# Optimization experiments

Measured on AMD Instinct MI355X. Metric: run time of the kernel, lower is better.

The kernel has to match this reference:

```python
"""Hybrid YOCO-style decoder trunk: RG-LRU layers (self-decoder) followed by forgetting-attention layers (cross-decoder).

Inputs:  x (BATCH, SEQ, D_MODEL) float32 residual stream, mem (BATCH, 256, D_MODEL) float32 memory tokens, plus weights.
Output:  (BATCH, SEQ, D_MODEL).
Layers 0..N_A-1 (mixer A): RMSNorm -> one combined projection [lru-x | lru-gate | mem-query] -> causal conv4 + RG-LRU (gelu gated)
  in parallel with 4-head memory cross-attention -> concat -> one output projection -> residual; RMSNorm -> PEER -> residual.
After the last A layer (including its PEER): one shared K / V / forget-gate projection of the stream (QK-normed keys,
  cumulative log forget gates), reused by every B layer.
Layers N_A..DEPTH-1 (mixer B): RMSNorm -> one combined projection [fox-query | mem-query] -> causal forgetting attention
  against the shared K/V in 128-query blocks, in parallel with memory cross-attention -> concat -> one output projection
  -> residual; RMSNorm -> PEER -> residual.
"""
import jax, jax.numpy as jnp
from jax import lax

D_MODEL = 2048
BATCH = 4
SEQ = 4096
DEPTH = 2

HEAD_DIM = 128
MIX_WIDTH = D_MODEL
MEM_WIDTH = D_MODEL // 4
N_MEM_HEADS = MEM_WIDTH // HEAD_DIM
N_MEM = 256
LRU_WIDTH = MIX_WIDTH - MEM_WIDTH
N_LRU_BLOCKS = LRU_WIDTH // HEAD_DIM
FOX_WIDTH = MIX_WIDTH - MEM_WIDTH
N_FOX_HEADS = FOX_WIDTH // HEAD_DIM
CONV_WIDTH = 4
LRU_C = 8.0
BLOCK_Q = 128
PEER_HEADS = 8
N_KEYS = 128
N_EXPERTS = N_KEYS * N_KEYS
PEER_TOPK = 16
D_QUERY = 256
PEER_HALF = D_QUERY // 2
PEER_CHUNK = 128
N_A_LAYERS = (DEPTH + 1) // 2
N_B_LAYERS = DEPTH // 2
RMS_EPS = 1e-6


def rmsnorm(x, g):
    xf = x.astype(jnp.float32)
    y = xf * lax.rsqrt(jnp.mean(xf * xf, axis=-1, keepdims=True) + RMS_EPS)
    return (y * g.astype(jnp.float32)).astype(x.dtype)


def causal_conv(x, w, b):
    c = x.shape[-1]
    y = lax.conv_general_dilated(x, w[:, None, :], window_strides=(1,), padding=((CONV_WIDTH - 1, 0),),
                                 dimension_numbers=('NWC', 'WIO', 'NWC'), feature_group_count=c)
    return y + b


def rg_lru(x, gate_w, gate_b, lam):
    b_, s_, c_ = x.shape
    xb = x.reshape(b_, s_, N_LRU_BLOCKS, HEAD_DIM)
    gates = (jnp.einsum('bsnc,ncg->bsng', xb, gate_w) + gate_b).astype(jnp.float32)
    r = jax.nn.sigmoid(gates[..., :HEAD_DIM]).reshape(b_, s_, c_)
    i = jax.nn.sigmoid(gates[..., HEAD_DIM:]).reshape(b_, s_, c_)
    log_a = -LRU_C * r * jax.nn.softplus(-lam.astype(jnp.float32))
    a = jnp.exp(log_a)
    u = jnp.sqrt(-jnp.expm1(2.0 * log_a)) * (i * x.astype(jnp.float32))

    def combine(left, right):
        a1, b1 = left
        a2, b2 = right
        return a1 * a2, a2 * b1 + b2

    _, h = lax.associative_scan(combine, (a, u), axis=1)
    return h.astype(x.dtype)


def mem_attention(qm, mem_n, w_kv, q_g, k_g):
    b_, s_, _ = qm.shape
    kv = mem_n @ w_kv
    k = rmsnorm(kv[..., :MEM_WIDTH].reshape(b_, N_MEM, N_MEM_HEADS, HEAD_DIM), k_g)
    v = kv[..., MEM_WIDTH:].reshape(b_, N_MEM, N_MEM_HEADS, HEAD_DIM)
    q = rmsnorm(qm.reshape(b_, s_, N_MEM_HEADS, HEAD_DIM), q_g)
    s = jnp.einsum('bshd,bmhd->bhsm', q, k).astype(jnp.float32) * (HEAD_DIM ** -0.5)
    p = jax.nn.softmax(s, axis=-1)
    o = jnp.einsum('bhsm,bmhd->bshd', p.astype(v.dtype), v)
    return o.reshape(b_, s_, MEM_WIDTH)


def shared_kv(x, norm_g, w_kvf, b_f, k_g):
    b_, s_, _ = x.shape
    z = rmsnorm(x, norm_g) @ w_kvf
    k = rmsnorm(z[..., :FOX_WIDTH].reshape(b_, s_, N_FOX_HEADS, HEAD_DIM), k_g)
    v = z[..., FOX_WIDTH:2 * FOX_WIDTH].reshape(b_, s_, N_FOX_HEADS, HEAD_DIM)
    log_f = jax.nn.log_sigmoid((z[..., 2 * FOX_WIDTH:] + b_f).astype(jnp.float32))
    c = jnp.cumsum(log_f, axis=1).transpose(0, 2, 1)
    return k, v, c


def forgetting_attention(q, k, v, c):
    b_, s_, h_, d_ = q.shape
    n_blocks = s_ // BLOCK_Q
    qb = q.reshape(b_, n_blocks, BLOCK_Q, h_, d_).transpose(1, 0, 2, 3, 4)
    cb = c.reshape(b_, h_, n_blocks, BLOCK_Q).transpose(2, 0, 1, 3)
    key_pos = jnp.arange(s_)

    def one_block(args):
        qi, ci, blk = args
        s = jnp.einsum('bqhd,bkhd->bhqk', qi, k).astype(jnp.float32) * (HEAD_DIM ** -0.5)
        s = s + ci[..., :, None] - c[:, :, None, :]
        q_pos = blk * BLOCK_Q + jnp.arange(BLOCK_Q)
        mask = key_pos[None, :] <= q_pos[:, None]
        s = jnp.where(mask, s, -jnp.inf)
        p = jax.nn.softmax(s, axis=-1)
        return jnp.einsum('bhqk,bkhd->bqhd', p.astype(v.dtype), v)

    out = lax.map(one_block, (qb, cb, jnp.arange(n_blocks)))
    return out.transpose(1, 0, 2, 3, 4).reshape(b_, s_, h_ * d_)


def peer(h, w_q, subkeys, u, v):
    b_, s_, d_ = h.shape
    t_ = b_ * s_
    hf = h.reshape(t_, d_)
    q = (hf @ w_q).reshape(t_, PEER_HEADS, 2, PEER_HALF)
    scores = jnp.einsum('thpc,hpkc->thpk', q, subkeys).astype(jnp.float32)
    top_s, top_i = lax.top_k(scores, PEER_TOPK)
    cand_s = top_s[:, :, 0, :, None] + top_s[:, :, 1, None, :]
    cand_i = top_i[:, :, 0, :, None] * N_KEYS + top_i[:, :, 1, None, :]
    best_s, best_j = lax.top_k(cand_s.reshape(t_, PEER_HEADS, PEER_TOPK * PEER_TOPK), PEER_TOPK)
    idx = jnp.take_along_axis(cand_i.reshape(t_, PEER_HEADS, PEER_TOPK * PEER_TOPK), best_j, axis=-1)
    g = jax.nn.softmax(best_s, axis=-1).astype(h.dtype)
    n_sel = PEER_HEADS * PEER_TOPK
    n_chunks = t_ // PEER_CHUNK

    def one_chunk(args):
        xc, ic, gc = args
        act = jax.nn.gelu(jnp.einsum('ced,cd->ce', u[ic], xc))
        return jnp.einsum('ce,ced->cd', gc * act, v[ic])

    out = lax.map(one_chunk, (hf.reshape(n_chunks, PEER_CHUNK, d_),
                              idx.reshape(n_chunks, PEER_CHUNK, n_sel),
                              g.reshape(n_chunks, PEER_CHUNK, n_sel)))
    return out.reshape(b_, s_, d_)


def setup_inputs(seed: int = 0) -> dict:
    key = jax.random.key(seed)
    ks = jax.random.split(key, 32)
    f32 = jnp.float32
    nrm = lambda k, shape, scale: jax.random.normal(k, shape, f32) * scale
    gain = lambda k, shape: 1.0 + 0.02 * jax.random.normal(k, shape, f32)
    a0 = jax.random.uniform(ks[8], (N_A_LAYERS, LRU_WIDTH), f32, 0.9, 0.999) ** (1.0 / LRU_C)
    return {
        "x": nrm(ks[0], (BATCH, SEQ, D_MODEL), 1.0),
        "mem": nrm(ks[1], (BATCH, N_MEM, D_MODEL), 1.0),
        "a_norm_g": gain(ks[2], (N_A_LAYERS, D_MODEL)),
        "a_w_in": nrm(ks[3], (N_A_LAYERS, D_MODEL, 2 * LRU_WIDTH + MEM_WIDTH), D_MODEL ** -0.5),
        "a_conv_w": nrm(ks[4], (N_A_LAYERS, CONV_WIDTH, LRU_WIDTH), CONV_WIDTH ** -0.5),
        "a_conv_b": nrm(ks[5], (N_A_LAYERS, LRU_WIDTH), 0.02),
        "a_gate_w": nrm(ks[6], (N_A_LAYERS, N_LRU_BLOCKS, HEAD_DIM, 2 * HEAD_DIM), HEAD_DIM ** -0.5),
        "a_gate_b": nrm(ks[7], (N_A_LAYERS, N_LRU_BLOCKS, 2 * HEAD_DIM), 0.02),
        "a_lambda": jnp.log(a0) - jnp.log1p(-a0),
        "a_w_out": nrm(ks[9], (N_A_LAYERS, MIX_WIDTH, D_MODEL), MIX_WIDTH ** -0.5),
        "s_norm_g": gain(ks[10], (D_MODEL,)),
        "s_w_kvf": nrm(ks[11], (D_MODEL, 2 * FOX_WIDTH + N_FOX_HEADS), D_MODEL ** -0.5),
        "s_b_f": 2.0 + 0.5 * jax.random.normal(ks[12], (N_FOX_HEADS,), f32),
        "s_k_norm_g": gain(ks[13], (HEAD_DIM,)),
        "b_norm_g": gain(ks[14], (N_B_LAYERS, D_MODEL)),
        "b_w_in": nrm(ks[15], (N_B_LAYERS, D_MODEL, FOX_WIDTH + MEM_WIDTH), D_MODEL ** -0.5),
        "b_q_norm_g": gain(ks[16], (N_B_LAYERS, HEAD_DIM)),
        "b_w_out": nrm(ks[17], (N_B_LAYERS, MIX_WIDTH, D_MODEL), MIX_WIDTH ** -0.5),
        "m_norm_g": gain(ks[18], (DEPTH, D_MODEL)),
        "m_w_kv": nrm(ks[19], (DEPTH, D_MODEL, 2 * MEM_WIDTH), D_MODEL ** -0.5),
        "m_q_norm_g": gain(ks[20], (DEPTH, HEAD_DIM)),
        "m_k_norm_g": gain(ks[21], (DEPTH, HEAD_DIM)),
        "p_norm_g": gain(ks[22], (DEPTH, D_MODEL)),
        "p_w_q": nrm(ks[23], (DEPTH, D_MODEL, PEER_HEADS * D_QUERY), D_MODEL ** -0.5),
        "p_subkeys": nrm(ks[24], (DEPTH, PEER_HEADS, 2, N_KEYS, PEER_HALF), PEER_HALF ** -0.5),
        "p_u": nrm(ks[25], (DEPTH, N_EXPERTS, D_MODEL), D_MODEL ** -0.5),
        "p_v": nrm(ks[26], (DEPTH, N_EXPERTS, D_MODEL), (PEER_HEADS * PEER_TOPK) ** -0.5),
    }


def reference(x, mem, a_norm_g, a_w_in, a_conv_w, a_conv_b, a_gate_w, a_gate_b, a_lambda, a_w_out,
              s_norm_g, s_w_kvf, s_b_f, s_k_norm_g, b_norm_g, b_w_in, b_q_norm_g, b_w_out,
              m_norm_g, m_w_kv, m_q_norm_g, m_k_norm_g, p_norm_g, p_w_q, p_subkeys, p_u, p_v):
    b_, s_, _ = x.shape
    k_sh = v_sh = c_sh = None
    for layer in range(DEPTH):
        mem_n = rmsnorm(mem, m_norm_g[layer])
        if layer < N_A_LAYERS:
            i = layer
            z = rmsnorm(x, a_norm_g[i]) @ a_w_in[i]
            xb = causal_conv(z[..., :LRU_WIDTH], a_conv_w[i], a_conv_b[i])
            yb = z[..., LRU_WIDTH:2 * LRU_WIDTH]
            qm = z[..., 2 * LRU_WIDTH:]
            main = rg_lru(xb, a_gate_w[i], a_gate_b[i], a_lambda[i]) * jax.nn.gelu(yb)
            w_out = a_w_out[i]
        else:
            if layer == N_A_LAYERS:
                k_sh, v_sh, c_sh = shared_kv(x, s_norm_g, s_w_kvf, s_b_f, s_k_norm_g)
            j = layer - N_A_LAYERS
            z = rmsnorm(x, b_norm_g[j]) @ b_w_in[j]
            q = rmsnorm(z[..., :FOX_WIDTH].reshape(b_, s_, N_FOX_HEADS, HEAD_DIM), b_q_norm_g[j])
            qm = z[..., FOX_WIDTH:]
            main = forgetting_attention(q, k_sh, v_sh, c_sh)
            w_out = b_w_out[j]
        mo = mem_attention(qm, mem_n, m_w_kv[layer], m_q_norm_g[layer], m_k_norm_g[layer])
        x = x + jnp.concatenate([main, mo], axis=-1) @ w_out
        x = x + peer(rmsnorm(x, p_norm_g[layer]), p_w_q[layer], p_subkeys[layer], p_u[layer], p_v[layer])
    return x
```

## Files before the change

kernel.hip:

```cpp
#include <hip/hip_runtime.h>
#include <hip/hip_cooperative_groups.h>
#include <cstdio>
#include <cstdint>
namespace cg = cooperative_groups;

#define LAS __attribute__((address_space(3)))
#define GAS __attribute__((address_space(1)))
typedef unsigned short bf16_t;
typedef short bf16x8 __attribute__((ext_vector_type(8)));
typedef short s16x4 __attribute__((ext_vector_type(4)));
typedef float f32x4 __attribute__((ext_vector_type(4)));
typedef float f32x2 __attribute__((ext_vector_type(2)));
typedef float f32x16 __attribute__((ext_vector_type(16)));
typedef unsigned u32x4 __attribute__((ext_vector_type(4)));
typedef unsigned u32x2 __attribute__((ext_vector_type(2)));
typedef _Float16 h2 __attribute__((ext_vector_type(2)));

constexpr int NB = 4, SEQ = 4096, T = NB * SEQ, DM = 2048, LRU = 1536, MEMW = 512, NMEM = 256, NH = 12, HD = 128;
constexpr int NIN0 = 3584, NL1 = 5120, NEXP = 16384, NMROW = NB * NMEM;
constexpr float EPS = 1e-6f;
constexpr int NTHREADS = 512, NWAVES = 8;

constexpr size_t MiB = 1u << 20;
constexpr size_t O_CTL = 0;
// ... 225 lines not shown
        } else if (mode == EM_MKV) {
#pragma unroll
            for (int ai = 0; ai < 2; ++ai)
#pragma unroll
                for (int m = 0; m < 4; ++m) { const int row = row0 + ai * 128 + m * 16;
#pragma unroll
                    for (int bj = 0; bj < 2; ++bj) { const f32x4 v0 = acc[ai][bj][m][0], v1 = acc[ai][bj][m][1];
                        st8(o16 + (size_t)row * NL1 + u.pn * 256 + bj * 128 + cin, v0, v1);
                        if (u.pn < 2) { float s = sq8(v0, v1); s = xsum16(s); s = xsum32(s);
                            if (fq == 0) ssq[(size_t)row * 112 + (u.pn * 2 + bj) * 4 + wc] = s; } } }
        } else if (mode == EM_GATE) {
            const int ch = u.pn * 128 + cin;
            const GAS bf16_t* xc = (const GAS bf16_t*)(ws + O_XC); GAS _Float16* LA = (GAS _Float16*)(ws + O_AA); GAS _Float16* UH = (GAS _Float16*)(ws + O_UU);
            const GAS float* spl = (const GAS float*)(ws + O_SPL) + ch; const GAS float* gb = gate_b + u.pn * 256 + cin;
#pragma unroll
            for (int n = 0; n < 2; ++n) {
                const f32x4 sp = *(const GAS f32x4*)(spl + 4 * n), br = *(const GAS f32x4*)(gb + 4 * n), bi = *(const GAS f32x4*)(gb + 128 + 4 * n);
#pragma unroll
                for (int ai = 0; ai < 2; ++ai)
#pragma unroll
                    for (int m = 0; m < 4; ++m) { const int row = row0 + ai * 128 + m * 16;
                        const u32x2 xw = *(const GAS u32x2*)(xc + (size_t)row * LRU + ch + 4 * n);
                        const f32x4 xv = {bf_lo(xw.x), bf_hi(xw.x), bf_lo(xw.y), bf_hi(xw.y)};
                        float lav[4], uvv[4];
#pragma unroll
                        for (int j = 0; j < 4; ++j) { const float r = sigmoidf_(acc[ai][0][m][n][j] + br[j]), ig = sigmoidf_(acc[ai][1][m][n][j] + bi[j]);
                            const float la = -8.f * r * sp[j];
                            lav[j] = la; uvv[j] = __builtin_amdgcn_sqrtf(one_minus_exp(2.f * la)) * (ig * xv[j]); }
                        { const h2 l0 = {(_Float16)lav[0], (_Float16)lav[1]}, l1 = {(_Float16)lav[2], (_Float16)lav[3]}, u0 = {(_Float16)uvv[0], (_Float16)uvv[1]}, u1 = {(_Float16)uvv[2], (_Float16)uvv[3]};
                          *(GAS u32x2*)(LA + (size_t)row * LRU + ch + 4 * n) = (u32x2){__builtin_bit_cast(unsigned, l0), __builtin_bit_cast(unsigned, l1)};
                          *(GAS u32x2*)(UH + (size_t)row * LRU + ch + 4 * n) = (u32x2){__builtin_bit_cast(unsigned, u0), __builtin_bit_cast(unsigned, u1)}; } }
            }
        } else if (mode == EM_RES) {
            GAS bf16_t* xs = (GAS bf16_t*)(ws + O_XS16); GAS float* rowss = (GAS float*)(ws + O_ROWSS); GAS unsigned char* x4p = ws + O_X4; GAS float* sxa = (GAS float*)(ws + O_SX);
#pragma unroll
            for (int ai = 0; ai < 2; ++ai)
#pragma unroll
                for (int m = 0; m < 4; ++m) { const int row = row0 + ai * 128 + m * 16; float s = 0.f;
#pragma unroll
                    for (int bj = 0; bj < 2; ++bj) { const size_t off = (size_t)row * DM + u.pn * 256 + bj * 128 + cin;
                        f32x4 r0, r1;
                        if (resid) { r0 = *(const GAS f32x4*)(resid + off); r1 = *(const GAS f32x4*)(resid + off + 4); }
                        else { const u32x4 w = *(const GAS u32x4*)(xs + off); r0 = (f32x4){bf_lo(w.x), bf_hi(w.x), bf_lo(w.y), bf_hi(w.y)}; r1 = (f32x4){bf_lo(w.z), bf_hi(w.z), bf_lo(w.w), bf_hi(w.w)}; }
                        const f32x4 v0 = acc[ai][bj][m][0] + r0, v1 = acc[ai][bj][m][1] + r1;
                        st8(xs + off, v0, v1); s += sq8(v0, v1);
                        float am = fmaxf(fmaxf(fmaxf(fabsf(v0[0]), fabsf(v0[1])), fmaxf(fabsf(v0[2]), fabsf(v0[3]))), fmaxf(fmaxf(fabsf(v1[0]), fabsf(v1[1])), fmaxf(fabsf(v1[2]), fabsf(v1[3]))));
                        am = xmax16(am); am = xmax32(am);
                        const float sc = fmaxf(am, 1e-20f) * (1.f / 119.f), qs = __builtin_amdgcn_rcpf(sc);
                        unsigned hw = 0u, lw = 0u;
#pragma unroll
                        for (int k = 0; k < 8; ++k) { const int b = __float_as_int(fmaf(k < 4 ? v0[k & 3] : v1[k & 3], qs, 12582912.f));
                            lw |= (unsigned)(b & 15) << (4 * k); hw |= (unsigned)(((b + 8) >> 4) & 15) << (4 * k); }
                        *(GAS u32x2*)(x4p + ((size_t)row * 64 + u.pn * 8 + bj * 4 + wc) * 32 + fq * 8) = (u32x2){hw, lw};
                        if (fq == 0) sxa[(size_t)(u.pn * 8 + bj * 4 + wc) * T + row] = sc; }
                    s = xsum16(s); s = xsum32(s);
                    if (fq == 0) rowss[(size_t)row * 32 + u.pn * 4 + wc] = s; }
        } else if (mode == EM_PQ) {
            const GAS float* rowss = (const GAS float*)(ws + O_ROWSS);
#pragma unroll
            for (int ai = 0; ai < 2; ++ai)
#pragma unroll
                for (int m = 0; m < 4; ++m) { const int row = row0 + ai * 128 + m * 16;
                    const f32x4 p0 = *(const GAS f32x4*)(rowss + (size_t)row * 32 + fq * 8), p1 = *(const GAS f32x4*)(rowss + (size_t)row * 32 + fq * 8 + 4);
                    float s = (p0[0] + p0[1]) + (p0[2] + p0[3]) + (p1[0] + p1[1]) + (p1[2] + p1[3]); s = xsum16(s); s = xsum32(s);
                    const float r = rsqrtf(s * (1.f / DM) + EPS);
#pragma unroll
                    for (int bj = 0; bj < 2; ++bj) st8(o16 + (size_t)row * DM + u.pn * 256 + bj * 128 + cin, acc[ai][bj][m][0] * r, acc[ai][bj][m][1] * r); }
        } else {
            const GAS float* rsp = (const GAS float*)(ws + O_RSP); GAS bf16_t* zl1 = (GAS bf16_t*)(ws + O_ZL1); GAS float* ssl1 = (GAS float*)(ws + O_SSL1);
            const int slot0 = u.pn < 6 ? u.pn * 2 : (u.pn >= 12 ? 12 + (u.pn - 12) * 2 : -1);
#pragma unroll
            for (int ai = 0; ai < 2; ++ai)
#pragma unroll
                for (int m = 0; m < 4; ++m) { const int row = row0 + ai * 128 + m * 16;
                    const f32x4 q0 = *(const GAS f32x4*)(rsp + (size_t)row * 8), q1 = *(const GAS f32x4*)(rsp + (size_t)row * 8 + 4);
                    const float r = rsqrtf(((q0[0] + q0[1]) + (q0[2] + q0[3]) + (q1[0] + q1[1]) + (q1[2] + q1[3])) * (1.f / DM) + EPS);
#pragma unroll
                    for (int bj = 0; bj < 2; ++bj) { const f32x4 v0 = acc[ai][bj][m][0] * r, v1 = acc[ai][bj][m][1] * r;
                        st8(zl1 + (size_t)row * NL1 + u.pn * 256 + bj * 128 + cin, v0, v1);
                        if (slot0 >= 0) { float s = sq8(v0, v1); s = xsum16(s); s = xsum32(s);
                            if (fq == 0) ssl1[(size_t)row * 112 + (slot0 + bj) * 4 + wc] = s; } } }
        }
    }
};

namespace att {
constexpr float SCALE = 0.08838834764831845f;
// ... 293 lines not shown
__device__ __forceinline__ void transpose_item_fp8(const GAS float* W, int ldw, const GAS float* gain, GAS unsigned char* WT, int ldt, LAS float* scr, int nblk, int item, int lane) {
    const int kb = item / nblk, nb = item % nblk, k0 = 64 * kb, n0 = 32 * nb;
    float wv[32];
#pragma unroll
    for (int i = 0; i < 32; ++i) wv[i] = W[(size_t)(k0 + 2 * i + (lane >> 5)) * ldw + n0 + (lane & 31)];
#pragma unroll
    for (int i = 0; i < 32; ++i) wv[i] *= gain[k0 + 2 * i + (lane >> 5)] * 64.f;
#pragma unroll
    for (int i = 0; i < 32; ++i) scr[(2 * i + (lane >> 5)) * 33 + (lane & 31)] = wv[i];
    asm volatile("s_waitcnt lgkmcnt(0)" ::: "memory");
    const int c = lane & 3;
#pragma unroll
    for (int j = 0; j < 2; ++j) { const int n = (lane >> 2) + 16 * j; const LAS float* sp = scr + (16 * c) * 33 + n; u32x4 o;
#pragma unroll
        for (int w = 0; w < 4; ++w) { int pk = __builtin_amdgcn_cvt_pk_fp8_f32(sp[(4 * w) * 33], sp[(4 * w + 1) * 33], 0, false); pk = __builtin_amdgcn_cvt_pk_fp8_f32(sp[(4 * w + 2) * 33], sp[(4 * w + 3) * 33], pk, true); o[w] = (unsigned)pk; }
        *(GAS u32x4*)(WT + (size_t)(n0 + n) * ldt + k0 + 16 * c) = o; }
    asm volatile("s_waitcnt lgkmcnt(0)" ::: "memory");
}
struct CtRow { f32x4 v[8]; GAS unsigned char* dst; int row, which; };
__device__ __forceinline__ void ct_load(Frame& F, int layer, int it, CtRow& R) {
    R.which = it & 1; R.row = it >> 1;
    const GAS float* src = F.in(R.which ? I_PV : I_PU) + ((size_t)layer * NEXP + R.row) * DM + F.lane * 4;
    R.dst = F.ws + O_TAB + (size_t)(layer * 2 + R.which) * TAB_ONE;
#pragma unroll
    for (int c = 0; c < 8; ++c) R.v[c] = __builtin_nontemporal_load((const GAS f32x4*)(src + c * 256));
}
__device__ __forceinline__ void ct_proc(Frame& F, int layer, CtRow& R) {
    const GAS float* gn = F.in(I_PNORM) + layer * DM + F.lane * 4;
    _Float16 shv = (_Float16)0.f;
#pragma unroll
    for (int c = 0; c < 8; ++c) { f32x4 x = R.v[c]; if (!R.which) x = x * *(const GAS f32x4*)(gn + c * 256);
        float amax = fmaxf(fmaxf(fabsf(x[0]), fabsf(x[1])), fmaxf(fabsf(x[2]), fabsf(x[3])));
        amax = wave_max(amax);
        const _Float16 sh = (_Float16)fmaxf(amax * (R.which ? 1.f / 6.f : 1.f / 7.f), 1e-6f);
        const float qs = __builtin_amdgcn_rcpf((float)sh);
        unsigned pk;
        if (R.which) { pk = __builtin_amdgcn_cvt_scalef32_pk_fp4_f32(0u, x[0] * qs, x[1] * qs, 1.0f, 0); pk = __builtin_amdgcn_cvt_scalef32_pk_fp4_f32(pk, x[2] * qs, x[3] * qs, 1.0f, 1); }
        else { const int q0 = (int)fminf(fmaxf(rintf(x[0] * qs), -7.f), 7.f), q1 = (int)fminf(fmaxf(rintf(x[1] * qs), -7.f), 7.f), q2 = (int)fminf(fmaxf(rintf(x[2] * qs), -7.f), 7.f), q3 = (int)fminf(fmaxf(rintf(x[3] * qs), -7.f), 7.f);
               pk = (unsigned)(q0 & 15) | ((unsigned)(q1 & 15) << 4) | ((unsigned)(q2 & 15) << 8) | ((unsigned)(q3 & 15) << 12); }
        *(GAS unsigned short*)(R.dst + ((size_t)c * NEXP + R.row) * 128 + F.lane * 2) = (unsigned short)pk;
        shv = (F.lane == c) ? sh : shv; }
    if (F.lane < 8) *(GAS unsigned short*)(R.dst + TAB_NIB + ((size_t)R.row * 8 + F.lane) * 2) = __builtin_bit_cast(unsigned short, shv);
}
__device__ __forceinline__ void convert_tables(Frame& F, int layer, int ibeg, int iend, int wk, int nwk) {
    if (ibeg + wk >= iend) return;
    const int ilast = ibeg + wk + ((iend - 1 - ibeg - wk) / nwk) * nwk;
    CtRow A, B;
    ct_load(F, layer, ibeg + wk, A);
    for (int it = ibeg + wk; it < iend; it += 2 * nwk) {
        ct_load(F, layer, it + nwk <= ilast ? it + nwk : ilast, B);
        ct_proc(F, layer, A);
        ct_load(F, layer, it + 2 * nwk <= ilast ? it + 2 * nwk : ilast, A);
        if (it + nwk < iend) ct_proc(F, layer, B);
    }
}
__device__ __forceinline__ void norm_row_bf16(const GAS float* xrow, const GAS float* gain, GAS bf16_t* orow, int lane) {
    f32x4 v[8]; float s = 0.f;
#pragma unroll
    for (int j = 0; j < 8; ++j) { v[j] = *(const GAS f32x4*)(xrow + j * 256 + lane * 4); s += (v[j][0] * v[j][0] + v[j][1] * v[j][1]) + (v[j][2] * v[j][2] + v[j][3] * v[j][3]); }
    const float r = rsqrtf(wave_sum(s) * (1.f / DM) + EPS);
#pragma unroll
    for (int j = 0; j < 8; ++j) { f32x4 g = gain ? *(const GAS f32x4*)(gain + j * 256 + lane * 4) : (f32x4){1.f, 1.f, 1.f, 1.f};
        u32x2 o; o.x = cvtpk(v[j][0] * r * g[0], v[j][1] * r * g[1]); o.y = cvtpk(v[j][2] * r * g[2], v[j][3] * r * g[3]);
        *(GAS u32x2*)(orow + j * 256 + lane * 4) = o; }
}
__device__ __forceinline__ void step_prologue(Frame& F, LAS unsigned char* lds) {
    LAS float* scr = (LAS float*)(lds + F.wave * 16384);
    GAS unsigned char* ws = F.ws;
    constexpr int I0 = 32 * (NIN0 / 32), I1 = 32 * 64, I2 = 32 * 96, I3 = 32 * 64, I4 = 32 * 64, I5 = 32 * 64, I6 = 32 * 64, I7 = 32 * 32, I8 = 32 * 32, I9 = 12 * 16;
    constexpr int NITEMS = I0 + I1 + I2 + I3 + I4 + I5 + I6 + I7 + I8 + I9;
#define TR_DESC(D, it_) do { int r = (it_) < NITEMS ? (it_) : NITEMS - 1; int nblk; \
        if (r < I0) { D = {F.in(I_AWIN), F.in(I_ANORM), (GAS bf16_t*)(ws + O_WIN0), NIN0, DM, 0, 0, 0}; nblk = NIN0 / 32; } else { r -= I0; \
// ... 196 lines not shown
        subkey_top16(qrow, subk + (size_t)(h * 2 + 0) * 128 * 128, r32, hi, ta);
        subkey_top16(qrow + 128, subk + (size_t)(h * 2 + 1) * 128 * 128, r32, hi, tb16);
        float va[16], vb[16];
#pragma unroll
        for (int i = 0; i < 16; ++i) { va[i] = unord_f(ta[i] & ~127); vb[i] = unord_f(tb16[i] & ~127); scr[i] = 127 - (ta[i] & 127); scr[16 + i] = 127 - (tb16[i] & 127); }
        int c2[64]; int n = 0;
#pragma unroll
        for (int i = 0; i < 16; ++i)
#pragma unroll
            for (int j = 0; j < 16; ++j) if ((i + 1) * (j + 1) <= 16) { c2[n] = (ord_i(va[i] + vb[j]) & ~255) | (255 - (i * 16 + j)); ++n; }
#pragma unroll
        for (int i = 50; i < 64; ++i) c2[i] = (int)0x80000000;
        top16_of_64(c2);
        asm volatile("s_waitcnt lgkmcnt(0)" ::: "memory");
        float sv[16], ex[16]; int ev[16]; float Z = 0.f;
#pragma unroll
        for (int r = 0; r < 16; ++r) { const int flat = 255 - (c2[r] & 255); sv[r] = unord_f(c2[r] & ~255); ev[r] = scr[flat >> 4] * 128 + scr[16 + (flat & 15)]; }
#pragma unroll
        for (int r = 0; r < 16; ++r) { ex[r] = fast_exp(sv[r] - sv[0]); Z += ex[r]; }
        const float iz = 1.f / Z;
        GAS int* ip = IDX + (size_t)tok * 128 + h * 16 + hi * 8; GAS float* gp = GW + (size_t)tok * 128 + h * 16 + hi * 8;
        int eo[8]; float go[8];
#pragma unroll
        for (int j = 0; j < 8; ++j) { eo[j] = hi ? ev[8 + j] : ev[j]; go[j] = (hi ? ex[8 + j] : ex[j]) * iz; }
        *(GAS u32x4*)ip = (u32x4){(unsigned)eo[0], (unsigned)eo[1], (unsigned)eo[2], (unsigned)eo[3]}; *(GAS u32x4*)(ip + 4) = (u32x4){(unsigned)eo[4], (unsigned)eo[5], (unsigned)eo[6], (unsigned)eo[7]};
        *(GAS f32x4*)gp = (f32x4){go[0], go[1], go[2], go[3]}; *(GAS f32x4*)(gp + 4) = (f32x4){go[4], go[5], go[6], go[7]};
        asm volatile("s_waitcnt lgkmcnt(0)" ::: "memory");
    }
}
__device__ __forceinline__ h2 as_h2(unsigned w) { return __builtin_bit_cast(h2, w); }
#define F4(W, s) __builtin_amdgcn_cvt_scalef32_pk_f16_fp4((W), 1.0f, (s))
#define H2F(us) ((float)__builtin_bit_cast(_Float16, (unsigned short)(us)))
__device__ __forceinline__ float sum8(float v) { v += dppf<0xB1>(v); v += dppf<0x4E>(v); v += dppf<0x141>(v); return v; }
__device__ __forceinline__ void step_xplanes(Frame& F) {
    const GAS bf16_t* xs = (const GAS bf16_t*)(F.ws + O_XS16); GAS unsigned char* x4 = F.ws + O_X4; GAS float* sx = (GAS float*)(F.ws + O_SX);
    const int tlast = F.gw + ((T - 1 - F.gw) / F.ngw) * F.ngw;
#define XP_LOAD(W, t_) do { const int tt_ = (t_) <= tlast ? (t_) : tlast; _Pragma("unroll") for (int c = 0; c < 4; ++c) W[c] = *(const GAS u32x4*)(xs + (size_t)tt_ * DM + F.lane * 32 + 8 * c); } while (0)
    u32x4 w[4], wn[4];
    XP_LOAD(w, F.gw);
    for (int t = F.gw; t < T; t += F.ngw) {
        XP_LOAD(wn, t + F.ngw);
        float xv[32]; float amax = 0.f;
#pragma unroll
        for (int c = 0; c < 4; ++c)
#pragma unroll
            for (int k = 0; k < 4; ++k) { xv[8 * c + 2 * k] = bf_lo(w[c][k]); xv[8 * c + 2 * k + 1] = bf_hi(w[c][k]); amax = fmaxf(amax, fmaxf(fabsf(xv[8 * c + 2 * k]), fabsf(xv[8 * c + 2 * k + 1]))); }
        amax = fmaxf(amax, dppf<0xB1>(amax)); amax = fmaxf(amax, dppf<0x4E>(amax)); amax = fmaxf(amax, dppf<0x141>(amax));
        const float sc = fmaxf(amax, 1e-20f) * (1.f / 119.f), qs = 1.f / sc;
        u32x4 hp, lp;
#pragma unroll
        for (int d = 0; d < 4; ++d) { unsigned hw = 0u, lw = 0u;
#pragma unroll
            for (int k = 0; k < 8; ++k) { const int q = (int)rintf(xv[8 * d + k] * qs); const int h = (q + 8) >> 4, l = q - 16 * h; hw |= (unsigned)(h & 15) << (4 * k); lw |= (unsigned)(l & 15) << (4 * k); }
            hp[d] = hw; lp[d] = lw; }
        *(GAS u32x4*)(x4 + ((size_t)t * 64 + F.lane) * 32) = hp; *(GAS u32x4*)(x4 + ((size_t)t * 64 + F.lane) * 32 + 16) = lp;
        if ((F.lane & 7) == 0) sx[(size_t)t * 8 + (F.lane >> 3)] = sc;
#pragma unroll
        for (int c = 0; c < 4; ++c) w[c] = wn[c];
    }
#undef XP_LOAD
}
__device__ __forceinline__ void step_upass(Frame& F, int layer, int G) {
    const int s = blockIdx.x & 7, wk = (blockIdx.x >> 3) * NWAVES + F.wave, nwk = (G >> 3) * NWAVES;
    const GAS unsigned char* UN = F.ws + O_TAB + (size_t)(layer * 2) * TAB_ONE + (size_t)s * NEXP * 128;
    const GAS int* IDX = (const GAS int*)(F.ws + O_IDX); const GAS unsigned char* x4 = F.ws + O_X4 + s * 256; const GAS float* sxp = (const GAS float*)(F.ws + O_SX) + (size_t)s * 8 * T;
    GAS _Float16* part = (GAS _Float16*)(F.ws + O_PART) + (size_t)s * T * 128;
    unsigned lo = (unsigned)F.lane; asm volatile("" : "+v"(lo));
    const unsigned j = lo >> 3, p = lo & 7;
    const int tlast = wk + ((T - 1 - wk) / nwk) * nwk;
#define U_LOADID(ID, t_, q_) do { const int tt_ = (t_) <= tlast ? (t_) : tlast; _Pragma("unroll") for (int b = 0; b < 4; ++b) ID[b] = IDX[(size_t)tt_ * 128 + (q_) * 32 + 8 * b + j]; } while (0)
#define U_LOADX(t_) do { const int tt_ = (t_) <= tlast ? (t_) : tlast; xhn = *(const GAS u32x4*)(x4 + (size_t)tt_ * 2048 + p * 32); xln = *(const GAS u32x4*)(x4 + (size_t)tt_ * 2048 + p * 32 + 16); sxn = sxp[(size_t)p * T + tt_]; } while (0)
#define U_ISSUE(UB, ID) do { _Pragma("unroll") for (int b = 0; b < 4; ++b) UB[b] = *(const GAS u32x4*)(UN + (unsigned)(ID[b] * 128 + (int)p * 16)); } while (0)
#define U_QUARTER(UB, vout, q_) do { _Pragma("unroll") for (int b = 0; b < 4; ++b) { int ah = 0, al = 0; \
            ah = __builtin_amdgcn_sdot8((int)UB[b].x, (int)xh.x, ah, false); al = __builtin_amdgcn_sdot8((int)UB[b].x, (int)xh.y, al, false); \
            ah = __builtin_amdgcn_sdot8((int)UB[b].y, (int)xh.z, ah, false); al = __builtin_amdgcn_sdot8((int)UB[b].y, (int)xh.w, al, false); \
            ah = __builtin_amdgcn_sdot8((int)UB[b].z, (int)xl.x, ah, false); al = __builtin_amdgcn_sdot8((int)UB[b].z, (int)xl.y, al, false); \
            ah = __builtin_amdgcn_sdot8((int)UB[b].w, (int)xl.z, ah, false); al = __builtin_amdgcn_sdot8((int)UB[b].w, (int)xl.w, al, false); \
            const float d = sum8((float)(16 * ah + al) * sxc); vout = (p == (unsigned)(4 * ((q_) & 1) + b)) ? d : vout; } } while (0)
    int idA[4], idB[4]; u32x4 u0[4], u1[4], u2[4], u3[4]; u32x4 xh, xl, xhn, xln; float sxc, sxn;
    U_LOADID(idA, wk, 0); U_LOADID(idB, wk, 1); U_LOADX(wk);
    U_ISSUE(u0, idA); U_LOADID(idA, wk, 2);
    U_ISSUE(u1, idB); U_LOADID(idB, wk, 3);
    U_ISSUE(u2, idA); U_LOADID(idA, wk + nwk, 0);
    xh = xhn; xl = xln; sxc = sxn;
    for (int t = wk; t < T; t += nwk) {
        float v0 = 0.f, v1 = 0.f;
        U_ISSUE(u3, idB); U_LOADID(idB, t + nwk, 1); U_LOADX(t + nwk);
        U_QUARTER(u0, v0, 0);
        U_ISSUE(u0, idA); U_LOADID(idA, t + nwk, 2);
        U_QUARTER(u1, v0, 1);
        U_ISSUE(u1, idB); U_LOADID(idB, t + nwk, 3);
        U_QUARTER(u2, v1, 2);
        U_ISSUE(u2, idA); U_LOADID(idA, t + 2 * nwk, 0);
        U_QUARTER(u3, v1, 3);
        part[(size_t)t * 128 + 8 * p + j] = (_Float16)v0; part[(size_t)t * 128 + 64 + 8 * p + j] = (_Float16)v1;
        xh = xhn; xl = xln; sxc = sxn;
    }
#undef U_LOADID
#undef U_LOADX
#undef U_ISSUE
#undef U_QUARTER
}
__device__ __forceinline__ void step_peer_reduce(Frame& F, int layer) {
    const GAS _Float16* part = (const GAS _Float16*)(F.ws + O_PART); const GAS float* GW = (const GAS float*)(F.ws + O_GW); const GAS int* IDX = (const GAS int*)(F.ws + O_IDX);
    const GAS float* rowss = (const GAS float*)(F.ws + O_ROWSS); GAS unsigned char* W8 = F.ws + O_W8;
    const GAS unsigned char* SU = F.ws + O_TAB + (size_t)(layer * 2) * TAB_ONE + TAB_NIB; const GAS unsigned char* SV = SU + TAB_ONE;
    constexpr int NIT = T * 2;
    struct SA { int id; float gw, rs; float p[8]; }; struct SB { u32x4 su, sv; };
#define RA(X, it_) do { const int ii_ = (it_) < NIT ? (it_) : NIT - 1; const size_t i_ = (size_t)ii_ * 64 + F.lane; X.id = IDX[i_]; X.gw = GW[i_]; X.rs = rowss[(size_t)(ii_ >> 1) * 32 + (F.lane & 31)]; \
        _Pragma("unroll") for (int s = 0; s < 8; ++s) X.p[s] = (float)part[(size_t)s * T * 128 + i_]; } while (0)
#define RB(Y, X) do { Y.su = *(const GAS u32x4*)(SU + (size_t)X.id * 16); Y.sv = *(const GAS u32x4*)(SV + (size_t)X.id * 16); } while (0)
#define RC(X, Y, it_) do { if ((it_) < NIT) { const size_t i_ = (size_t)(it_) * 64 + F.lane; const float r = rsqrtf(wave_sum(X.rs) * (0.5f / DM) + EPS); float d = 0.f; \
        _Pragma("unroll") for (int s = 0; s < 8; ++s) d += X.p[s] * (float)__builtin_bit_cast(_Float16, (unsigned short)(Y.su[s >> 1] >> (16 * (s & 1)))); \
        const float w = X.gw * gelu_tanh(d * r) * 256.f; \
        _Pragma("unroll") for (int s = 0; s < 8; ++s) { const float ws = w * (float)__builtin_bit_cast(_Float16, (unsigned short)(Y.sv[s >> 1] >> (16 * (s & 1)))); \
            W8[(size_t)s * T * 128 + i_] = (unsigned char)(__builtin_amdgcn_cvt_pk_fp8_f32(ws, 0.f, 0, false) & 0xff); } } } while (0)
    SA a0, a1, a2; SB b0, b1;
    RA(a0, F.gw); RA(a1, F.gw + F.ngw); RB(b0, a0);
    for (int it = F.gw; it < NIT; it += F.ngw) {
        RA(a2, it + 2 * F.ngw); RB(b1, a1);
        RC(a0, b0, it);
        a0 = a1; a1 = a2; b0 = b1;
    }
#undef RA
#undef RB
#undef RC
}
__device__ __forceinline__ void step_vpass(Frame& F, int layer, int G, bool dry, LAS unsigned char* lds) {
    typedef pg8::v8i_t v8i_t;
    const int s = blockIdx.x & 7, wk = (blockIdx.x >> 3) * NWAVES + F.wave, nwk = (G >> 3) * NWAVES;
    const GAS unsigned char* VN = F.ws + O_TAB + (size_t)(layer * 2 + 1) * TAB_ONE + (size_t)s * NEXP * 128;
    const GAS int* IDX = (const GAS int*)(F.ws + O_IDX); const GAS unsigned char* W8 = F.ws + O_W8 + (size_t)s * T * 128;
    GAS bf16_t* xs = (GAS bf16_t*)(F.ws + O_XS16); GAS float* rsp = (GAS float*)(F.ws + O_RSP);
    unsigned lo = (unsigned)F.lane; asm volatile("" : "+v"(lo));
// ... 214 lines not shown
                    r.O = (GAS bf16_t*)(ws + O_CAT) + row0 * DM + h * 128;
                    const GAS float* ss = (const GAS float*)(ws + O_SSL1);
                    r.qss = ss + row0 * 112 + (12 + h) * 4; r.kss = ss + (size_t)b * SEQ * 112 + h * 4; r.cc = (const GAS float*)(ws + O_CC) + (size_t)bh * SEQ; r.gg = (const GAS float*)(ws + O_GG) + 384;
                    r.P0 = qb * 256; r.skv = SEQ;
                } else {
                    const int l = st == ST_A_MEM0 ? 0 : 1; const int i = blockIdx.x, qblk = i >> 2, h = i & 3, b = qblk >> 4; const size_t row0 = (size_t)qblk * 256;
                    r.Q = (const GAS bf16_t*)(ws + O_ZL1) + row0 * NL1 + 4608 + h * 128; r.qss = (const GAS float*)(ws + O_SSL1) + row0 * 112 + (24 + h) * 4;
                    const GAS bf16_t* kv = (const GAS bf16_t*)(ws + O_MKV) + ((size_t)l * NMROW + b * NMEM) * NL1;
                    r.K = kv + h * 128; r.V = kv + 512 + h * 128; r.kss = (const GAS float*)(ws + O_MKSS) + ((size_t)l * NMROW + b * NMEM) * 112 + h * 4;
                    r.O = (GAS bf16_t*)(ws + O_CAT) + row0 * DM + LRU + h * 128; r.cc = nullptr; r.gg = (const GAS float*)(ws + O_GG) + 128 * (1 + l);
                    r.P0 = SEQ; r.skv = NMEM;
                }
                att::Seam S;
                int tid_u; MAKE_TID(tid_u);
#ifndef DIS_ATTN
                if (st == ST_A_FOX) { att::attn_prime(r, (char*)lds, S, tid_u); att::attn_block(r, (char*)lds, S, tid_u); }
                else att::mem_attn_unit(r, (char*)lds, tid_u);
#endif
            }
        } else {
            MAKE_FRAME(F);
            switch (st) {
#ifndef DIS_MISC
            case ST_PROLOGUE: step_prologue(F, (LAS unsigned char*)lds); break;
            case ST_CONV: step_conv(F); break;
            case ST_SCAN1: step_scan1(F); break;
            case ST_SCAN2: step_scan2(F); break;
#endif
#ifndef DIS_TOPK
            case ST_TOPK0: step_topk(F, (LAS unsigned char*)lds, 0); break;
            case ST_TOPK1: step_topk(F, (LAS unsigned char*)lds, 1); break;
#endif
#ifndef DIS_GATHER
            case ST_UPASS0: step_upass(F, 0, G); break;
            case ST_UPASS1: step_upass(F, 1, G); break;
            case ST_PRED0: step_peer_reduce(F, 0); break;
            case ST_PRED1: step_peer_reduce(F, 1); break;
            case ST_VPASS0: step_vpass(F, 0, G, rep + 1 < nrep, (LAS unsigned char*)lds); break;
            case ST_VPASS1: step_vpass(F, 1, G, rep + 1 < nrep, (LAS unsigned char*)lds); break;
#endif
#ifndef DIS_MISC
            case ST_CPREFIX: step_cprefix(F, (LAS unsigned char*)lds); convert_tables(F, 1, G > 160 ? CONV1_SPLIT : 0, 2 * NEXP, F.gw, F.ngw); break;
#endif
            default: break;
            }
        }
        if (rep + 1 < nrep) xcd_barrier(gbar, wave_s);
      }
        if (((SYNC_AFTER >> st) & 1u) && st + 1 < args.hi) xcd_barrier(gbar, wave_s);
    }
}

#ifndef N_LAUNCH_MODE
#define N_LAUNCH_MODE 1
#endif
extern "C" void kernel_launch(void* const* d_in, const int* in_sizes, int n_in, void* d_out, int out_size, void* d_ws, size_t ws_size, hipStream_t stream) {
    static int grid = 0;
    if (grid == 0) {
        if (n_in != N_IN || in_sizes[0] != T * DM || out_size != T * DM || ws_size < WS_END) {
            fprintf(stderr, "kernel_launch: unexpected shapes (n_in %d, in0 %d, out %d, ws %zu, need %zu)\n", n_in, n_in > 0 ? in_sizes[0] : -1, out_size, ws_size, (size_t)WS_END); grid = -1; return; }
        int dev = 0, cus = 0, per_cu = 0;
        hipGetDevice(&dev); hipDeviceGetAttribute(&cus, hipDeviceAttributeMultiprocessorCount, dev);
        hipFuncSetAttribute((const void*)yoco_fwd, hipFuncAttributeMaxDynamicSharedMemorySize, LDS_BYTES);
        hipOccupancyMaxActiveBlocksPerMultiprocessor(&per_cu, (const void*)yoco_fwd, NTHREADS, LDS_BYTES);
        if (per_cu < 1) { fprintf(stderr, "kernel_launch: occupancy query says %d blocks per CU\n", per_cu); grid = -1; return; }
        grid = cus - cus % 8;
        (void)hipGetLastError();
    }
// ... 23 lines not shown
```

Measured before the change: 2.593 ms.

## Compute PEER U-pass dot products with scaled FP4xFP8 MFMA instead of sdot8

Result: no change. 2.551 ms (-1.6%).

```diff
diff --git a/kernel.hip b/kernel.hip
--- a/kernel.hip
+++ b/kernel.hip
@@ -281,7 +281,7 @@
                           *(GAS u32x2*)(UH + (size_t)row * LRU + ch + 4 * n) = (u32x2){__builtin_bit_cast(unsigned, u0), __builtin_bit_cast(unsigned, u1)}; } }
             }
         } else if (mode == EM_RES) {
-            GAS bf16_t* xs = (GAS bf16_t*)(ws + O_XS16); GAS float* rowss = (GAS float*)(ws + O_ROWSS); GAS unsigned char* x4p = ws + O_X4; GAS float* sxa = (GAS float*)(ws + O_SX);
+            GAS bf16_t* xs = (GAS bf16_t*)(ws + O_XS16); GAS float* rowss = (GAS float*)(ws + O_ROWSS);
 #pragma unroll
             for (int ai = 0; ai < 2; ++ai)
 #pragma unroll
@@ -292,16 +292,7 @@
                         if (resid) { r0 = *(const GAS f32x4*)(resid + off); r1 = *(const GAS f32x4*)(resid + off + 4); }
                         else { const u32x4 w = *(const GAS u32x4*)(xs + off); r0 = (f32x4){bf_lo(w.x), bf_hi(w.x), bf_lo(w.y), bf_hi(w.y)}; r1 = (f32x4){bf_lo(w.z), bf_hi(w.z), bf_lo(w.w), bf_hi(w.w)}; }
                         const f32x4 v0 = acc[ai][bj][m][0] + r0, v1 = acc[ai][bj][m][1] + r1;
-                        st8(xs + off, v0, v1); s += sq8(v0, v1);
-                        float am = fmaxf(fmaxf(fmaxf(fabsf(v0[0]), fabsf(v0[1])), fmaxf(fabsf(v0[2]), fabsf(v0[3]))), fmaxf(fmaxf(fabsf(v1[0]), fabsf(v1[1])), fmaxf(fabsf(v1[2]), fabsf(v1[3]))));
-                        am = xmax16(am); am = xmax32(am);
-                        const float sc = fmaxf(am, 1e-20f) * (1.f / 119.f), qs = __builtin_amdgcn_rcpf(sc);
-                        unsigned hw = 0u, lw = 0u;
-#pragma unroll
-                        for (int k = 0; k < 8; ++k) { const int b = __float_as_int(fmaf(k < 4 ? v0[k & 3] : v1[k & 3], qs, 12582912.f));
-                            lw |= (unsigned)(b & 15) << (4 * k); hw |= (unsigned)(((b + 8) >> 4) & 15) << (4 * k); }
-                        *(GAS u32x2*)(x4p + ((size_t)row * 64 + u.pn * 8 + bj * 4 + wc) * 32 + fq * 8) = (u32x2){hw, lw};
-                        if (fq == 0) sxa[(size_t)(u.pn * 8 + bj * 4 + wc) * T + row] = sc; }
+                        st8(xs + off, v0, v1); s += sq8(v0, v1); }
                     s = xsum16(s); s = xsum32(s);
                     if (fq == 0) rowss[(size_t)row * 32 + u.pn * 4 + wc] = s; }
         } else if (mode == EM_PQ) {
@@ -661,12 +652,9 @@
     for (int c = 0; c < 8; ++c) { f32x4 x = R.v[c]; if (!R.which) x = x * *(const GAS f32x4*)(gn + c * 256);
         float amax = fmaxf(fmaxf(fabsf(x[0]), fabsf(x[1])), fmaxf(fabsf(x[2]), fabsf(x[3])));
         amax = wave_max(amax);
-        const _Float16 sh = (_Float16)fmaxf(amax * (R.which ? 1.f / 6.f : 1.f / 7.f), 1e-6f);
+        const _Float16 sh = (_Float16)fmaxf(amax * (1.f / 6.f), 1e-6f);
         const float qs = __builtin_amdgcn_rcpf((float)sh);
-        unsigned pk;
-        if (R.which) { pk = __builtin_amdgcn_cvt_scalef32_pk_fp4_f32(0u, x[0] * qs, x[1] * qs, 1.0f, 0); pk = __builtin_amdgcn_cvt_scalef32_pk_fp4_f32(pk, x[2] * qs, x[3] * qs, 1.0f, 1); }
-        else { const int q0 = (int)fminf(fmaxf(rintf(x[0] * qs), -7.f), 7.f), q1 = (int)fminf(fmaxf(rintf(x[1] * qs), -7.f), 7.f), q2 = (int)fminf(fmaxf(rintf(x[2] * qs), -7.f), 7.f), q3 = (int)fminf(fmaxf(rintf(x[3] * qs), -7.f), 7.f);
-               pk = (unsigned)(q0 & 15) | ((unsigned)(q1 & 15) << 4) | ((unsigned)(q2 & 15) << 8) | ((unsigned)(q3 & 15) << 12); }
+        unsigned pk = __builtin_amdgcn_cvt_scalef32_pk_fp4_f32(0u, x[0] * qs, x[1] * qs, 1.0f, 0); pk = __builtin_amdgcn_cvt_scalef32_pk_fp4_f32(pk, x[2] * qs, x[3] * qs, 1.0f, 1);
         *(GAS unsigned short*)(R.dst + ((size_t)c * NEXP + R.row) * 128 + F.lane * 2) = (unsigned short)pk;
         shv = (F.lane == c) ? sh : shv; }
     if (F.lane < 8) *(GAS unsigned short*)(R.dst + TAB_NIB + ((size_t)R.row * 8 + F.lane) * 2) = __builtin_bit_cast(unsigned short, shv);
@@ -929,74 +917,65 @@
 #define F4(W, s) __builtin_amdgcn_cvt_scalef32_pk_f16_fp4((W), 1.0f, (s))
 #define H2F(us) ((float)__builtin_bit_cast(_Float16, (unsigned short)(us)))
 __device__ __forceinline__ float sum8(float v) { v += dppf<0xB1>(v); v += dppf<0x4E>(v); v += dppf<0x141>(v); return v; }
-__device__ __forceinline__ void step_xplanes(Frame& F) {
-    const GAS bf16_t* xs = (const GAS bf16_t*)(F.ws + O_XS16); GAS unsigned char* x4 = F.ws + O_X4; GAS float* sx = (GAS float*)(F.ws + O_SX);
-    const int tlast = F.gw + ((T - 1 - F.gw) / F.ngw) * F.ngw;
-#define XP_LOAD(W, t_) do { const int tt_ = (t_) <= tlast ? (t_) : tlast; _Pragma("unroll") for (int c = 0; c < 4; ++c) W[c] = *(const GAS u32x4*)(xs + (size_t)tt_ * DM + F.lane * 32 + 8 * c); } while (0)
-    u32x4 w[4], wn[4];
-    XP_LOAD(w, F.gw);
-    for (int t = F.gw; t < T; t += F.ngw) {
-        XP_LOAD(wn, t + F.ngw);
-        float xv[32]; float amax = 0.f;
-#pragma unroll
-        for (int c = 0; c < 4; ++c)
-#pragma unroll
-            for (int k = 0; k < 4; ++k) { xv[8 * c + 2 * k] = bf_lo(w[c][k]); xv[8 * c + 2 * k + 1] = bf_hi(w[c][k]); amax = fmaxf(amax, fmaxf(fabsf(xv[8 * c + 2 * k]), fabsf(xv[8 * c + 2 * k + 1]))); }
-        amax = fmaxf(amax, dppf<0xB1>(amax)); amax = fmaxf(amax, dppf<0x4E>(amax)); amax = fmaxf(amax, dppf<0x141>(amax));
-        const float sc = fmaxf(amax, 1e-20f) * (1.f / 119.f), qs = 1.f / sc;
-        u32x4 hp, lp;
-#pragma unroll
-        for (int d = 0; d < 4; ++d) { unsigned hw = 0u, lw = 0u;
-#pragma unroll
-            for (int k = 0; k < 8; ++k) { const int q = (int)rintf(xv[8 * d + k] * qs); const int h = (q + 8) >> 4, l = q - 16 * h; hw |= (unsigned)(h & 15) << (4 * k); lw |= (unsigned)(l & 15) << (4 * k); }
-            hp[d] = hw; lp[d] = lw; }
-        *(GAS u32x4*)(x4 + ((size_t)t * 64 + F.lane) * 32) = hp; *(GAS u32x4*)(x4 + ((size_t)t * 64 + F.lane) * 32 + 16) = lp;
-        if ((F.lane & 7) == 0) sx[(size_t)t * 8 + (F.lane >> 3)] = sc;
-#pragma unroll
-        for (int c = 0; c < 4; ++c) w[c] = wn[c];
-    }
-#undef XP_LOAD
-}
-__device__ __forceinline__ void step_upass(Frame& F, int layer, int G) {
+__device__ __forceinline__ void step_upass(Frame& F, int layer, int G, LAS unsigned char* lds) {
+    typedef pg8::v8i_t v8i_t;
     const int s = blockIdx.x & 7, wk = (blockIdx.x >> 3) * NWAVES + F.wave, nwk = (G >> 3) * NWAVES;
     const GAS unsigned char* UN = F.ws + O_TAB + (size_t)(layer * 2) * TAB_ONE + (size_t)s * NEXP * 128;
-    const GAS int* IDX = (const GAS int*)(F.ws + O_IDX); const GAS unsigned char* x4 = F.ws + O_X4 + s * 256; const GAS float* sxp = (const GAS float*)(F.ws + O_SX) + (size_t)s * 8 * T;
+    const GAS int* IDX = (const GAS int*)(F.ws + O_IDX); const GAS bf16_t* xs = (const GAS bf16_t*)(F.ws + O_XS16) + s * 256;
     GAS _Float16* part = (GAS _Float16*)(F.ws + O_PART) + (size_t)s * T * 128;
     unsigned lo = (unsigned)F.lane; asm volatile("" : "+v"(lo));
-    const unsigned j = lo >> 3, p = lo & 7;
+    const unsigned j = lo >> 3, p = lo & 7, c = lo & 15, kq = lo >> 4;
+    LAS unsigned char* img = lds + F.wave * 16384; LAS unsigned char* xrow = lds + 131072 + F.wave * 256;
+    LAS unsigned char* wrp = img + j * 128 + ((p ^ j) << 4);
+    const LAS unsigned char* rd0 = img + c * 128 + ((kq ^ (c & 7)) << 4);
+    const LAS unsigned char* rd1 = img + c * 128 + (((4 + kq) ^ (c & 7)) << 4);
     const int tlast = wk + ((T - 1 - wk) / nwk) * nwk;
 #define U_LOADID(ID, t_, q_) do { const int tt_ = (t_) <= tlast ? (t_) : tlast; _Pragma("unroll") for (int b = 0; b < 4; ++b) ID[b] = IDX[(size_t)tt_ * 128 + (q_) * 32 + 8 * b + j]; } while (0)
-#define U_LOADX(t_) do { const int tt_ = (t_) <= tlast ? (t_) : tlast; xhn = *(const GAS u32x4*)(x4 + (size_t)tt_ * 2048 + p * 32); xln = *(const GAS u32x4*)(x4 + (size_t)tt_ * 2048 + p * 32 + 16); sxn = sxp[(size_t)p * T + tt_]; } while (0)
+#define U_LOADX(t_) do { const int tt_ = (t_) <= tlast ? (t_) : tlast; xn = *(const GAS u32x2*)(xs + (size_t)tt_ * DM + lo * 4); } while (0)
 #define U_ISSUE(UB, ID) do { _Pragma("unroll") for (int b = 0; b < 4; ++b) UB[b] = *(const GAS u32x4*)(UN + (unsigned)(ID[b] * 128 + (int)p * 16)); } while (0)
-#define U_QUARTER(UB, vout, q_) do { _Pragma("unroll") for (int b = 0; b < 4; ++b) { int ah = 0, al = 0; \
-            ah = __builtin_amdgcn_sdot8((int)UB[b].x, (int)xh.x, ah, false); al = __builtin_amdgcn_sdot8((int)UB[b].x, (int)xh.y, al, false); \
-            ah = __builtin_amdgcn_sdot8((int)UB[b].y, (int)xh.z, ah, false); al = __builtin_amdgcn_sdot8((int)UB[b].y, (int)xh.w, al, false); \
-            ah = __builtin_amdgcn_sdot8((int)UB[b].z, (int)xl.x, ah, false); al = __builtin_amdgcn_sdot8((int)UB[b].z, (int)xl.y, al, false); \
-            ah = __builtin_amdgcn_sdot8((int)UB[b].w, (int)xl.z, ah, false); al = __builtin_amdgcn_sdot8((int)UB[b].w, (int)xl.w, al, false); \
-            const float d = sum8((float)(16 * ah + al) * sxc); vout = (p == (unsigned)(4 * ((q_) & 1) + b)) ? d : vout; } } while (0)
-    int idA[4], idB[4]; u32x4 u0[4], u1[4], u2[4], u3[4]; u32x4 xh, xl, xhn, xln; float sxc, sxn;
+#define U_WRITE(UB, q_) do { _Pragma("unroll") for (int b = 0; b < 4; ++b) *(LAS u32x4*)(wrp + (4 * (q_) + b) * 1024) = UB[b]; } while (0)
+#define U_MM(g0) do { u32x4 a0[4], a1[4]; _Pragma("unroll") for (int g = 0; g < 4; ++g) { a0[g] = *(const LAS u32x4*)(rd0 + ((g0) + g) * 2048); a1[g] = *(const LAS u32x4*)(rd1 + ((g0) + g) * 2048); } \
+        _Pragma("unroll") for (int g = 0; g < 4; ++g) { \
+            f32x4 c_ = __builtin_amdgcn_mfma_scale_f32_16x16x128_f8f6f4((v8i_t){(int)a0[g].x, (int)a0[g].y, (int)a0[g].z, (int)a0[g].w, 0, 0, 0, 0}, bop0, zero4, 4, 0, 0, 127, 0, 127); \
+            acc[(g0) + g] = __builtin_amdgcn_mfma_scale_f32_16x16x128_f8f6f4((v8i_t){(int)a1[g].x, (int)a1[g].y, (int)a1[g].z, (int)a1[g].w, 0, 0, 0, 0}, bop1, c_, 4, 0, 0, 127, 0, 127); } } while (0)
+    int idA[4], idB[4]; u32x4 u0[4], u1[4], u2[4], u3[4]; u32x2 xc, xn;
     U_LOADID(idA, wk, 0); U_LOADID(idB, wk, 1); U_LOADX(wk);
     U_ISSUE(u0, idA); U_LOADID(idA, wk, 2);
     U_ISSUE(u1, idB); U_LOADID(idB, wk, 3);
     U_ISSUE(u2, idA); U_LOADID(idA, wk + nwk, 0);
-    xh = xhn; xl = xln; sxc = sxn;
+    xc = xn;
     for (int t = wk; t < T; t += nwk) {
-        float v0 = 0.f, v1 = 0.f;
         U_ISSUE(u3, idB); U_LOADID(idB, t + nwk, 1); U_LOADX(t + nwk);
-        U_QUARTER(u0, v0, 0);
+        const float x0 = bf_lo(xc.x), x1 = bf_hi(xc.x), x2 = bf_lo(xc.y), x3 = bf_hi(xc.y);
+        const float amax = wave_max(fmaxf(fmaxf(fabsf(x0), fabsf(x1)), fmaxf(fabsf(x2), fabsf(x3))));
+        const float sc = fmaxf(amax, 1e-20f) * (1.f / 448.f), qs = __builtin_amdgcn_rcpf(sc);
+        { int pk = __builtin_amdgcn_cvt_pk_fp8_f32(x0 * qs, x1 * qs, 0, false); pk = __builtin_amdgcn_cvt_pk_fp8_f32(x2 * qs, x3 * qs, pk, true); *(LAS int*)(xrow + lo * 4) = pk; }
+        U_WRITE(u0, 0);
         U_ISSUE(u0, idA); U_LOADID(idA, t + nwk, 2);
-        U_QUARTER(u1, v0, 1);
+        U_WRITE(u1, 1);
         U_ISSUE(u1, idB); U_LOADID(idB, t + nwk, 3);
-        U_QUARTER(u2, v1, 2);
+        U_WRITE(u2, 2);
         U_ISSUE(u2, idA); U_LOADID(idA, t + 2 * nwk, 0);
-        U_QUARTER(u3, v1, 3);
-        part[(size_t)t * 128 + 8 * p + j] = (_Float16)v0; part[(size_t)t * 128 + 64 + 8 * p + j] = (_Float16)v1;
-        xh = xhn; xl = xln; sxc = sxn;
+        U_WRITE(u3, 3);
+        v8i_t bop0, bop1;
+        { const u32x4 b00 = *(const LAS u32x4*)(xrow + kq * 16), b01 = *(const LAS u32x4*)(xrow + 64 + kq * 16), b10 = *(const LAS u32x4*)(xrow + 128 + kq * 16), b11 = *(const LAS u32x4*)(xrow + 192 + kq * 16);
+          bop0 = (v8i_t){(int)b00.x, (int)b00.y, (int)b00.z, (int)b00.w, (int)b01.x, (int)b01.y, (int)b01.z, (int)b01.w};
+          bop1 = (v8i_t){(int)b10.x, (int)b10.y, (int)b10.z, (int)b10.w, (int)b11.x, (int)b11.y, (int)b11.z, (int)b11.w}; }
+        const f32x4 zero4 = {0.f, 0.f, 0.f, 0.f};
+        f32x4 acc[8];
+        U_MM(0); U_MM(4);
+        f32x4 o = acc[0];
+#pragma unroll
+        for (int m = 1; m < 8; ++m) o = ((c & 7) == (unsigned)m) ? acc[m] : o;
+        { const h2 o0 = {(_Float16)(o[0] * sc), (_Float16)(o[1] * sc)}, o1 = {(_Float16)(o[2] * sc), (_Float16)(o[3] * sc)};
+          *(GAS u32x2*)(part + (size_t)t * 128 + 16 * (c & 7) + 4 * kq) = (u32x2){__builtin_bit_cast(unsigned, o0), __builtin_bit_cast(unsigned, o1)}; }
+        xc = xn;
     }
 #undef U_LOADID
 #undef U_LOADX
 #undef U_ISSUE
-#undef U_QUARTER
+#undef U_WRITE
+#undef U_MM
 }
 __device__ __forceinline__ void step_peer_reduce(Frame& F, int layer) {
     const GAS _Float16* part = (const GAS _Float16*)(F.ws + O_PART); const GAS float* GW = (const GAS float*)(F.ws + O_GW); const GAS int* IDX = (const GAS int*)(F.ws + O_IDX);
@@ -1277,8 +1256,8 @@
             case ST_TOPK1: step_topk(F, (LAS unsigned char*)lds, 1); break;
 #endif
 #ifndef DIS_GATHER
-            case ST_UPASS0: step_upass(F, 0, G); break;
-            case ST_UPASS1: step_upass(F, 1, G); break;
+            case ST_UPASS0: step_upass(F, 0, G, (LAS unsigned char*)lds); break;
+            case ST_UPASS1: step_upass(F, 1, G, (LAS unsigned char*)lds); break;
             case ST_PRED0: step_peer_reduce(F, 0); break;
             case ST_PRED1: step_peer_reduce(F, 1); break;
             case ST_VPASS0: step_vpass(F, 0, G, rep + 1 < nrep, (LAS unsigned char*)lds); break;
```
